# Kernel tuning notes

Measured on AMD Instinct MI355X. Metric: run time of the kernel, lower is better.

Reference implementation:

```python
"""One inference step (DEPTH layers) of a hybrid parallel-branch decoder trunk.

Each layer (sandwich-normalised, NoPE):
  h = RMSNorm(x)
  [q | k | v | B | C | u | gate_logits] = h @ w_in          (one combined input projection)
  attention branch: sliding-window (128) GQA with learned per-head sinks -> @ w_attn_o (to D_MODEL)
  conv branch:      B * conv3(C * u) (causal depthwise width-3)      -> @ w_conv_o (to D_MODEL)
  merged = sigmoid(g_attn) * attn_branch + sigmoid(g_conv) * conv_branch
  x = x + RMSNorm(merged @ w_out)
  x = x + RMSNorm(W_down relu(W_up RMSNorm(x))^2)

Inputs:
  x_prompt   (BATCH, SEQ, D_MODEL)          positions 0..SEQ-1
  x_sample   (DEC_BATCH, DEC_SEQ, D_MODEL)  positions PAST_LEN..PAST_LEN+DEC_SEQ-1
  cache_k    (DEPTH, DEC_BATCH, CACHE_LEN, N_KV_HEADS, HEAD_DIM)  keys of the last CACHE_LEN positions
  cache_v    (DEPTH, DEC_BATCH, CACHE_LEN, N_KV_HEADS, HEAD_DIM)
  state_conv (DEPTH, DEC_BATCH, CONV_WIDTH-1, CONV_DIM)           last 2 conv-input rows
  weights stacked along a leading DEPTH axis.
Returns the tuple:
  (y_prompt (BATCH, SEQ, D_MODEL),
   y_sample (DEC_BATCH, DEC_SEQ, D_MODEL),
   new_k_prompt (DEPTH, BATCH, CACHE_LEN, N_KV_HEADS, HEAD_DIM),
   new_v_prompt (DEPTH, BATCH, CACHE_LEN, N_KV_HEADS, HEAD_DIM),
   new_conv_prompt (DEPTH, BATCH, CONV_WIDTH-1, CONV_DIM),
   new_k_sample (DEPTH, DEC_BATCH, CACHE_LEN, N_KV_HEADS, HEAD_DIM),
   new_v_sample (DEPTH, DEC_BATCH, CACHE_LEN, N_KV_HEADS, HEAD_DIM),
   new_conv_sample (DEPTH, DEC_BATCH, CONV_WIDTH-1, CONV_DIM))
"""
import jax, jax.numpy as jnp
from jax import lax

D_MODEL = 1024
BATCH = 8
SEQ = 2048
DEPTH = 2
DEC_BATCH = 128
DEC_SEQ = 8
PAST_LEN = 8192

HEAD_DIM = 64
N_HEADS = 8
N_KV_HEADS = 2
GROUP = N_HEADS // N_KV_HEADS
ATTN_DIM = N_HEADS * HEAD_DIM
KV_DIM = N_KV_HEADS * HEAD_DIM
WINDOW = 128
BLOCK = WINDOW
CONV_DIM = D_MODEL // 2
CONV_WIDTH = 3
D_FF = 4 * D_MODEL
N_BRANCH = 2
IN_DIM = ATTN_DIM + 2 * KV_DIM + 3 * CONV_DIM + N_BRANCH * D_MODEL
CACHE_LEN = min(WINDOW, PAST_LEN)
EPS = 1e-6


def rms_norm(x, g):
    xf = x.astype(jnp.float32)
    y = xf * lax.rsqrt(jnp.mean(xf * xf, axis=-1, keepdims=True) + EPS)
    return (y * g.astype(jnp.float32)).astype(x.dtype)


def split_projection(z):
    outs = []
    off = 0
    for width in (ATTN_DIM, KV_DIM, KV_DIM, CONV_DIM, CONV_DIM, CONV_DIM, N_BRANCH * D_MODEL):
        outs.append(z[..., off:off + width])
        off += width
    return outs


def attend(q, k, v, mask, sinks):
    s = jnp.einsum('...qkgd,...skd->...kgqs', q, k).astype(jnp.float32) * (HEAD_DIM ** -0.5)
    s = jnp.where(mask, s, -jnp.inf)
    sink = jnp.broadcast_to(sinks.astype(jnp.float32)[:, :, None, None], s.shape[:-1] + (1,))
    p = jax.nn.softmax(jnp.concatenate([s, sink], axis=-1), axis=-1)[..., :-1]
    return jnp.einsum('...kgqs,...skd->...qkgd', p.astype(v.dtype), v)


def window_attention_prompt(q, k, v, sinks):
    n, s = q.shape[:2]
    nb = s // BLOCK
    qb = q.reshape(n, nb, BLOCK, N_KV_HEADS, GROUP, HEAD_DIM)

    def with_prev(t):
        tb = t.reshape(n, nb, BLOCK, N_KV_HEADS, HEAD_DIM)
        prev = jnp.pad(tb[:, :-1], ((0, 0), (1, 0), (0, 0), (0, 0), (0, 0)))
        return jnp.concatenate([prev, tb], axis=2)

    kk, vv = with_prev(k), with_prev(v)
    rel = jnp.arange(BLOCK)[:, None] + BLOCK - jnp.arange(2 * BLOCK)[None, :]
    band = (rel >= 0) & (rel < WINDOW)
    kpos = (jnp.arange(nb)[:, None] - 1) * BLOCK + jnp.arange(2 * BLOCK)[None, :]
    mask = (band[None] & (kpos >= 0)[:, None, :])[:, None, None]
    o = attend(qb, kk, vv, mask, sinks)
    return o.reshape(n, s, ATTN_DIM)


def window_attention_sample(q, k_new, v_new, k_buf, v_buf, sinks):
    n, t = q.shape[:2]
    l = k_buf.shape[1]
    kk = jnp.concatenate([k_buf, k_new], axis=1)
    vv = jnp.concatenate([v_buf, v_new], axis=1)
    rel = (l + jnp.arange(t))[:, None] - jnp.arange(l + t)[None, :]
    mask = (rel >= 0) & (rel < WINDOW)
    o = attend(q, kk, vv, mask, sinks)
    return o.reshape(n, t, ATTN_DIM), kk[:, t:], vv[:, t:]


def causal_short_conv(u, u_prev, w):
    t = u.shape[1]
    up = jnp.concatenate([u_prev, u], axis=1)
    z = w[0] * up[:, 0:t]
    for i in range(1, CONV_WIDTH):
        z = z + w[i] * up[:, i:i + t]
    return z, up[:, up.shape[1] - (CONV_WIDTH - 1):]


def decoder_layer(x, buf_k, buf_v, buf_conv, g_mix_pre, g_mix_post, g_mlp_pre, g_mlp_post,
                  w_in, attn_sinks, conv_w, w_attn_o, w_conv_o, w_out, w_up, w_down):
    n, t, _ = x.shape
    h = rms_norm(x, g_mix_pre)
    q, k, v, b_gate, c_gate, u_in, gate_logits = split_projection(h @ w_in)
    q = q.reshape(n, t, N_KV_HEADS, GROUP, HEAD_DIM)
    k = k.reshape(n, t, N_KV_HEADS, HEAD_DIM)
    v = v.reshape(n, t, N_KV_HEADS, HEAD_DIM)
    sinks = attn_sinks.reshape(N_KV_HEADS, GROUP)
    u = c_gate * u_in
    if buf_k is None:
        attn = window_attention_prompt(q, k, v, sinks)
        new_k = k[:, t - CACHE_LEN:]
        new_v = v[:, t - CACHE_LEN:]
        conv_prev = jnp.zeros((n, CONV_WIDTH - 1, CONV_DIM), u.dtype)
    else:
        attn, new_k, new_v = window_attention_sample(q, k, v, buf_k, buf_v, sinks)
        conv_prev = buf_conv
    z, new_conv = causal_short_conv(u, conv_prev, conv_w)
    attn_branch = attn @ w_attn_o
    conv_branch = (b_gate * z) @ w_conv_o
    gates = jax.nn.sigmoid(gate_logits).reshape(n, t, N_BRANCH, D_MODEL)
    mixed = (gates[..., 0, :] * attn_branch + gates[..., 1, :] * conv_branch) @ w_out
    x = x + rms_norm(mixed, g_mix_post)
    hm = rms_norm(x, g_mlp_pre)
    ff = jnp.square(jax.nn.relu(hm @ w_up)) @ w_down
    x = x + rms_norm(ff, g_mlp_post)
    return x, new_k, new_v, new_conv


def setup_inputs(seed: int = 0) -> dict:
    key = jax.random.key(seed)
    ks = jax.random.split(key, 20)
    f32 = jnp.float32

    def nrm(k, shape, scale):
        return jax.random.normal(k, shape, f32) * scale

    def gain(k):
        return 1.0 + 0.01 * jax.random.normal(k, (DEPTH, D_MODEL), f32)

    return {
        'x_prompt': nrm(ks[0], (BATCH, SEQ, D_MODEL), 1.0),
        'x_sample': nrm(ks[1], (DEC_BATCH, DEC_SEQ, D_MODEL), 1.0),
        'cache_k': nrm(ks[2], (DEPTH, DEC_BATCH, CACHE_LEN, N_KV_HEADS, HEAD_DIM), 1.0),
        'cache_v': nrm(ks[3], (DEPTH, DEC_BATCH, CACHE_LEN, N_KV_HEADS, HEAD_DIM), 1.0),
        'state_conv': nrm(ks[4], (DEPTH, DEC_BATCH, CONV_WIDTH - 1, CONV_DIM), 1.0),
        'g_mix_pre': gain(ks[5]),
        'g_mix_post': gain(ks[6]),
        'g_mlp_pre': gain(ks[7]),
        'g_mlp_post': gain(ks[8]),
        'w_in': nrm(ks[9], (DEPTH, D_MODEL, IN_DIM), D_MODEL ** -0.5),
        'attn_sinks': nrm(ks[10], (DEPTH, N_HEADS), 0.5),
        'conv_w': nrm(ks[11], (DEPTH, CONV_WIDTH, CONV_DIM), CONV_WIDTH ** -0.5),
        'w_attn_o': nrm(ks[12], (DEPTH, ATTN_DIM, D_MODEL), ATTN_DIM ** -0.5),
        'w_conv_o': nrm(ks[13], (DEPTH, CONV_DIM, D_MODEL), CONV_DIM ** -0.5),
        'w_out': nrm(ks[14], (DEPTH, D_MODEL, D_MODEL), D_MODEL ** -0.5),
        'w_up': nrm(ks[15], (DEPTH, D_MODEL, D_FF), D_MODEL ** -0.5),
        'w_down': nrm(ks[16], (DEPTH, D_FF, D_MODEL), D_FF ** -0.5),
    }


def reference(x_prompt, x_sample, cache_k, cache_v, state_conv, g_mix_pre, g_mix_post,
              g_mlp_pre, g_mlp_post, w_in, attn_sinks, conv_w, w_attn_o, w_conv_o, w_out,
              w_up, w_down):
    yp, ys = x_prompt, x_sample
    kp, vp, cp, kd, vd, cd = [], [], [], [], [], []
    for l in range(DEPTH):
        params = (g_mix_pre[l], g_mix_post[l], g_mlp_pre[l], g_mlp_post[l], w_in[l],
                  attn_sinks[l], conv_w[l], w_attn_o[l], w_conv_o[l], w_out[l], w_up[l], w_down[l])
        yp, nk, nv, nc = decoder_layer(yp, None, None, None, *params)
        kp.append(nk); vp.append(nv); cp.append(nc)
        ys, nk, nv, nc = decoder_layer(ys, cache_k[l], cache_v[l], state_conv[l], *params)
        kd.append(nk); vd.append(nv); cd.append(nc)
    new_k_prompt = jnp.stack(kp)
    new_v_prompt = jnp.stack(vp)
    new_conv_prompt = jnp.stack(cp)
    new_k_sample = jnp.stack(kd)
    new_v_sample = jnp.stack(vd)
    new_conv_sample = jnp.stack(cd)
    return (yp, ys, new_k_prompt, new_v_prompt, new_conv_prompt, new_k_sample, new_v_sample, new_conv_sample)
```

## Files before the change

kernel.hip:

```cpp
#include <hip/hip_runtime.h>
#include <hip/hip_cooperative_groups.h>
#include <cstdio>
#include <cstdint>
namespace cg = cooperative_groups;
namespace pg8 {
#define PG8_LAS __attribute__((address_space(3)))
typedef unsigned short bf16_t;
typedef short bf16x8 __attribute__((ext_vector_type(8)));
typedef float f32x4 __attribute__((ext_vector_type(4)));
typedef unsigned u32x4 __attribute__((ext_vector_type(4)));
constexpr int BM = 256, BK = 64, HALF = 128, HTB = HALF * BK * 2  , STAGE_BYTES = 8 * HTB, NXCD = 8, WGM = 8;

__host__ __device__ __forceinline__ int lds_byte(int r, int c) { const int st = (r >> 4) * 2 + (c >> 5), rr = r & 15, cc = c & 31, ob = rr * 64 + cc * 2; return st * 1024 + (ob ^ (((ob >> 9) & 1) << 5)); }
__host__ __device__ __forceinline__ void stage_rc(int b, int& R, int& C) { const int st = b / 1024, sb = b % 1024, swz = sb ^ (((sb >> 9) & 1) << 5); R = (st >> 1) * 16 + swz / 64; C = (st & 1) * 32 + (swz % 64) / 2; }
__host__ __device__ __forceinline__ int perm32(int rho) { const int n = rho >> 4, i = rho & 15; return 8 * (i >> 2) + 4 * n + (i & 3); }

struct Unit { int pm, pn, pa, pb, w, koff, nt; };
struct Gemm { const bf16_t* A; const bf16_t* Bt; int M, N, K; };

struct StaticOrder {
    int nM, nN, nwg, G, c;
    __host__ __device__ __forceinline__ void init(int M, int N, int G_, int c_) { nM = M / BM; nN = N / BM; nwg = nM * nN; G = G_; c = c_; }
    __host__ __device__ __forceinline__ bool next(int i, Unit& u) const {
        const long L = (long)i * G + c; if (L >= nwg) return false;
// ... 165 lines not shown
constexpr int NSL = 8;
static_assert(WS_W + W_END * 2 <= WS_Z && WS_Z + (size_t)M * ZP * 2 <= WS_S1 && WS_S1 + (size_t)M * DM * 2 <= WS_S2 && WS_S2 + (size_t)(M + 1024) * DM * 2 <= WS_END, "ws map");

constexpr int LDS_BYTES = 147456;
constexpr int NTHREADS = 512, NWAVES = 8;

__device__ __forceinline__ float bf2f(unsigned b) { return __uint_as_float(b << 16); }
typedef float f32x2_t __attribute__((ext_vector_type(2))); typedef __bf16 bf16x2_t __attribute__((ext_vector_type(2)));
__device__ __forceinline__ unsigned pk2(float lo, float hi) { const f32x2_t v = {lo, hi}; const bf16x2_t b = __builtin_convertvector(v, bf16x2_t); return __builtin_bit_cast(unsigned, b); }
__device__ __forceinline__ float wave_sum(float v) {
#pragma unroll
    for (int o = 1; o < 64; o <<= 1) v += __shfl_xor(v, o);
    return v;
}
__device__ __forceinline__ void unpack8(const u32x4 v, float (&f)[8]) {
    f[0] = bf2f(v.x & 0xffffu); f[1] = __uint_as_float(v.x & 0xffff0000u); f[2] = bf2f(v.y & 0xffffu); f[3] = __uint_as_float(v.y & 0xffff0000u);
    f[4] = bf2f(v.z & 0xffffu); f[5] = __uint_as_float(v.z & 0xffff0000u); f[6] = bf2f(v.w & 0xffffu); f[7] = __uint_as_float(v.w & 0xffff0000u);
}
__device__ __forceinline__ u32x4 pack8(const float (&f)[8]) { u32x4 w; w.x = pk2(f[0], f[1]); w.y = pk2(f[2], f[3]); w.z = pk2(f[4], f[5]); w.w = pk2(f[6], f[7]); return w; }
__device__ __forceinline__ float sigmoidf_fast(float x) { return __builtin_amdgcn_rcpf(1.0f + __builtin_amdgcn_exp2f(-x * LOG2E)); }

template <int MODE> struct Epi {
    static constexpr bool PERM = true, AFTER_DRAIN = false;
    bf16_t* O; int ldc; const float* r; const bf16_t* Z; float* part;
    __device__ __forceinline__ void operator()(const f32x4 (&acc)[2][2][4][2], const pg8::Unit& u, int wr, int wc, int fr, int fq) const {
        const int row0 = u.pm * 256 + wr * 64 + fr, col0 = u.pn * 256 + wc * 32 + 8 * fq;
#pragma unroll
        for (int ai = 0; ai < 2; ++ai)
#pragma unroll
            for (int m = 0; m < 4; ++m) {
                const int row = row0 + ai * 128 + m * 16;
                float rs = 1.f;
                if (MODE == 1 || MODE == 6) rs = r[row];
#pragma unroll
                for (int bj = 0; bj < 2; ++bj) {
                    const int col = col0 + bj * 128;
                    const f32x4 a0 = acc[ai][bj][m][0], a1 = acc[ai][bj][m][1];
                    float v[8] = {a0[0], a0[1], a0[2], a0[3], a1[0], a1[1], a1[2], a1[3]};
                    if (MODE == 4 && u.pm >= MP / 256) {
                        float* pd = part + ((size_t)u.w * MS + (row - MP)) * DM + col;
                        *(f32x4*)pd = a0; *(f32x4*)(pd + 4) = a1; continue; }
                    bf16_t* dst = O + (size_t)(row + ((MODE == 3 && u.pm >= MP / 256) ? u.w * MS : 0)) * ldc + col;
                    if (MODE == 1) {
#pragma unroll
                        for (int e = 0; e < 8; ++e) v[e] *= rs;
                        if (u.pn >= 9) {
#pragma unroll
                            for (int e = 0; e < 8; ++e) v[e] = sigmoidf_fast(v[e]);
                        }
                    } else if (MODE == 3) {
                        float gt[8]; unpack8(*(const u32x4*)(Z + (size_t)row * ZP + ZGA + u.w * 1024 + col), gt);
#pragma unroll
                        for (int e = 0; e < 8; ++e) v[e] *= gt[e];
                        if (u.w == 1 && u.pm < MP / 256) { float t[8]; unpack8(*(const u32x4*)dst, t);
#pragma unroll
                            for (int e = 0; e < 8; ++e) v[e] += t[e]; }
                    } else if (MODE == 6) {
#pragma unroll
                        for (int e = 0; e < 8; ++e) { const float q = fmaxf(v[e] * rs, 0.f); v[e] = q * q; }
                    }
                    *(u32x4*)dst = pack8(v);
                }
            }
    }
};

struct PairOrder {
    pg8::StaticOrder so; int c;
    __device__ __forceinline__ void init(int G_, int c_) { so.init(MP, DM, G_, c_); c = c_; }
    __device__ __forceinline__ bool next(int i, pg8::Unit& u) const {
        const int np = (so.nwg - c + so.G - 1) / so.G;
        pg8::Unit t; t.pm = 0; t.pn = 0; t.pa = 0; t.pb = 0; t.w = 0; t.koff = 0; t.nt = 0;
        bool ok;
        if (i < 2 * np) { ok = so.next(i >> 1, t); t.w = i & 1; }
        else { const int j = (i - 2 * np) * so.G + c; ok = j < 32; t.pm = MP / 256 + ((j >> 3) & 3); t.pn = (j >> 1) & 3; t.w = j & 1; }
        t.koff = 0; t.nt = 0; t.pa = t.w * (M / 256) + t.pm; t.pb = t.w * 4 + t.pn; u = t; return ok; }
    __device__ __forceinline__ void a_ready(const pg8::Unit&) const {}
    __device__ __forceinline__ void done(const pg8::Unit&) const {}
};
struct SliceOrder {
    pg8::StaticOrder so; int c, ntl, wrapk;
    __device__ __forceinline__ void init(int G_, int c_, int ntl_, int wrapk_) { so.init(MP, DM, G_, c_); c = c_; ntl = ntl_; wrapk = wrapk_; }
    __device__ __forceinline__ bool next(int i, pg8::Unit& u) const {
        const int nsl = (c < 16 * NSL) ? (16 * NSL - c + so.G - 1) / so.G : 0;
        pg8::Unit t; t.pm = 0; t.pn = 0; t.pa = 0; t.pb = 0; t.w = 0; t.koff = 0; t.nt = 0;
        bool ok;
        if (i < nsl) { const int j = i * so.G + c, tile = j / NSL, s = j % NSL, kt0 = s * ntl, src = kt0 / wrapk; ok = true;
            t.pm = MP / 256 + (tile >> 2); t.pn = tile & 3; t.w = s; t.pa = MP / 256 + src * 4 + (tile >> 2); t.pb = t.pn; t.koff = (kt0 % wrapk) * 128; t.nt = ntl; }
        else ok = so.next(i - nsl, t);
        u = t; return ok; }
    __device__ __forceinline__ void a_ready(const pg8::Unit&) const {}
    __device__ __forceinline__ void done(const pg8::Unit&) const {}
};

__device__ __forceinline__ void transpose_item(const float* W, const float* gk, int K, int N, bf16_t* WT, int row_off, LAS float* scr, int item, int lane) {
    const int nblk = N / 32, kb = item / nblk, nb = item % nblk, k0 = 64 * kb, n0 = 32 * nb;
    float wv[32];
#pragma unroll
    for (int i = 0; i < 32; ++i) { const int kk = 2 * i + (lane >> 5); wv[i] = W[(size_t)(k0 + kk) * N + n0 + (lane & 31)]; }
    if (gk) {
#pragma unroll
        for (int i = 0; i < 32; ++i) wv[i] *= gk[k0 + 2 * i + (lane >> 5)];
    }
#pragma unroll
    for (int i = 0; i < 32; ++i) { const int kk = 2 * i + (lane >> 5); scr[kk * 33 + (lane & 31)] = wv[i]; }
    asm volatile("s_waitcnt lgkmcnt(0)" ::: "memory");
    const int c = lane & 7;
#pragma unroll
    for (int j = 0; j < 4; ++j) { const int n = (lane >> 3) + 8 * j; const LAS float* s = scr + (8 * c) * 33 + n;
        u32x4 o; o.x = pk2(s[0 * 33], s[1 * 33]); o.y = pk2(s[2 * 33], s[3 * 33]); o.z = pk2(s[4 * 33], s[5 * 33]); o.w = pk2(s[6 * 33], s[7 * 33]);
        *(u32x4*)(WT + (size_t)(row_off + n0 + n) * K + k0 + 8 * c) = o; }
    asm volatile("s_waitcnt lgkmcnt(0)" ::: "memory");
}
struct Args { const float* in[17]; float* out; unsigned char* ws; };

__device__ __forceinline__ void convert_weights(const Args& a, int l, bf16_t* Wb, LAS unsigned char* lds, int gw, int NGW, int wave, int lane) {
    LAS float* scr = (LAS float*)(lds + wave * 16384);
    constexpr int I_IN = 16 * 136, I_AO = 8 * 32, I_CO = 8 * 32, I_OUT = 16 * 32, I_UP = 16 * 128, I_DN = 64 * 32;
    constexpr int NITEMS = I_IN + I_AO + I_CO + I_OUT + I_UP + I_DN;
    const float* w_in = a.in[9] + (size_t)l * DM * IN_DIM; const float* w_ao = a.in[12] + (size_t)l * ATT * DM; const float* w_co = a.in[13] + (size_t)l * CD * DM;
    const float* w_out = a.in[14] + (size_t)l * DM * DM; const float* w_up = a.in[15] + (size_t)l * DM * FF; const float* w_dn = a.in[16] + (size_t)l * FF * DM;
    const float* g_pre = a.in[5] + l * DM; const float* g_mlp = a.in[7] + l * DM;
    for (int it = gw; it < NITEMS; it += NGW) {
        int r = it;
        if (r < I_IN) { transpose_item(w_in, g_pre, DM, IN_DIM, Wb + W_IN, 0, scr, r, lane); continue; } r -= I_IN;
        if (r < I_AO) { transpose_item(w_ao, nullptr, ATT, DM, Wb + W_BR, 0, scr, r, lane); continue; } r -= I_AO;
        if (r < I_CO) { transpose_item(w_co, nullptr, CD, DM, Wb + W_BR, 1024, scr, r, lane); continue; } r -= I_CO;
        if (r < I_OUT) { transpose_item(w_out, nullptr, DM, DM, Wb + W_OUT, 0, scr, r, lane); continue; } r -= I_OUT;
        if (r < I_UP) { transpose_item(w_up, g_mlp, DM, FF, Wb + W_UP, 0, scr, r, lane); continue; } r -= I_UP;
        transpose_item(w_dn, nullptr, FF, DM, Wb + W_DN, 0, scr, r, lane);
    }
}

__device__ __forceinline__ void rows_prologue(const float* xp, const float* xs, bf16_t* xb, float* r, int gw, int NGW, int lane) {
    for (int row0 = gw; row0 < M; row0 += 4 * NGW) {
        f32x4 v[4][4];
#pragma unroll
        for (int b = 0; b < 4; ++b) { const int row = row0 + b * NGW;
            if (row < M) { const float* xr = (row < MP) ? xp + (size_t)row * DM : xs + (size_t)(row - MP) * DM;
#pragma unroll
                for (int j = 0; j < 4; ++j) v[b][j] = *(const f32x4*)(xr + 4 * lane + 256 * j); } }
#pragma unroll
        for (int b = 0; b < 4; ++b) { const int row = row0 + b * NGW;
            if (row < M) { float ss = 0.f;
#pragma unroll
                for (int j = 0; j < 4; ++j) ss += (v[b][j][0] * v[b][j][0] + v[b][j][1] * v[b][j][1]) + (v[b][j][2] * v[b][j][2] + v[b][j][3] * v[b][j][3]);
                ss = wave_sum(ss);
#pragma unroll
                for (int j = 0; j < 4; ++j) { u32x2 w; w.x = pk2(v[b][j][0], v[b][j][1]); w.y = pk2(v[b][j][2], v[b][j][3]); *(u32x2*)(xb + (size_t)row * DM + 4 * lane + 256 * j) = w; }
                if (lane == 0) r[row] = 1.0f / sqrtf(ss * (1.0f / DM) + EPS); } }
    }
}
constexpr int RB = 4;
__device__ __forceinline__ void rows_residual(const bf16_t* src, const float* part, const float* xin_p, const float* xin_s, const float* g, float* xout, bf16_t* xb, float* r, int gw, int NGW, int lane) {
    f32x4 gv[4];
#pragma unroll
    for (int j = 0; j < 4; ++j) gv[j] = *(const f32x4*)(g + 4 * lane + 256 * j);
    for (int row0 = gw; row0 < M; row0 += RB * NGW) {
        f32x4 s[RB][4], x[RB][4];
#pragma unroll
        for (int b = 0; b < RB; ++b) {
            const int row = row0 + b * NGW;
            if (row < M) {
                const float* xr = (row < MP) ? xin_p + (size_t)row * DM : xin_s + (size_t)(row - MP) * DM;
#pragma unroll
                for (int j = 0; j < 4; ++j) { x[b][j] = *(const f32x4*)(xr + 4 * lane + 256 * j);
                    if (row < MP) { const u32x2 w = *(const u32x2*)(src + (size_t)row * DM + 4 * lane + 256 * j);
                        s[b][j][0] = bf2f(w.x & 0xffffu); s[b][j][1] = __uint_as_float(w.x & 0xffff0000u); s[b][j][2] = bf2f(w.y & 0xffffu); s[b][j][3] = __uint_as_float(w.y & 0xffff0000u); }
                    else { const float* pp = part + (size_t)(row - MP) * DM + 4 * lane + 256 * j; s[b][j] = *(const f32x4*)pp;
#pragma unroll
                        for (int q = 1; q < NSL; ++q) s[b][j] += *(const f32x4*)(pp + (size_t)q * MS * DM); } }
            }
        }
#pragma unroll
        for (int b = 0; b < RB; ++b) {
            const int row = row0 + b * NGW;
            if (row < M) {
                float ss = 0.f;
#pragma unroll
                for (int j = 0; j < 4; ++j) ss += (s[b][j][0] * s[b][j][0] + s[b][j][1] * s[b][j][1]) + (s[b][j][2] * s[b][j][2] + s[b][j][3] * s[b][j][3]);
                ss = wave_sum(ss);
                const float rm = 1.0f / sqrtf(ss * (1.0f / DM) + EPS);
                float s2 = 0.f;
#pragma unroll
                for (int j = 0; j < 4; ++j) { x[b][j] = x[b][j] + s[b][j] * rm * gv[j]; s2 += (x[b][j][0] * x[b][j][0] + x[b][j][1] * x[b][j][1]) + (x[b][j][2] * x[b][j][2] + x[b][j][3] * x[b][j][3]); }
                s2 = wave_sum(s2);
#pragma unroll
                for (int j = 0; j < 4; ++j) { *(f32x4*)(xout + (size_t)row * DM + 4 * lane + 256 * j) = x[b][j];
                    u32x2 w; w.x = pk2(x[b][j][0], x[b][j][1]); w.y = pk2(x[b][j][2], x[b][j][3]); *(u32x2*)(xb + (size_t)row * DM + 4 * lane + 256 * j) = w; }
                if (lane == 0) r[row] = 1.0f / sqrtf(s2 * (1.0f / DM) + EPS);
            }
        }
    }
}

constexpr int KS_STRIDE = 72, VT_STRIDE = 264;
constexpr int VT_OFF = 256 * KS_STRIDE * 2;
constexpr float SC_L2 = 0.125f * LOG2E;

template <bool SAMPLE>
__device__ __forceinline__ void attn_qtile(const LAS unsigned char* lds, const bf16_t* Z, bf16_t* AO, int qrow, int head, int iq, int tb, bool has_prev, float sink_l2, int lane) {
    const int q = lane & 15, g = lane >> 4;
    const bf16x8 qf0 = *(const bf16x8*)(Z + (size_t)qrow * ZP + ZQ + head * 64 + 8 * g);
    const bf16x8 qf1 = *(const bf16x8*)(Z + (size_t)qrow * ZP + ZQ + head * 64 + 32 + 8 * g);
    f32x4 s[10];
    const LAS unsigned char* kbase = lds + ((tb * 16 + q) * KS_STRIDE + 8 * g) * 2;
    const int lo1 = (!SAMPLE && !has_prev && iq < 127) ? 128 : iq + 1;
    const unsigned span = (unsigned)(iq + 128 - lo1);
    const int d0 = tb * 16 + 4 * g - lo1;
    float mx = sink_l2;
#pragma unroll
    for (int t = 0; t < 10; ++t) {
        const bf16x8 a0 = *(const LAS bf16x8*)(kbase + t * 16 * KS_STRIDE * 2);
        const bf16x8 a1 = *(const LAS bf16x8*)(kbase + t * 16 * KS_STRIDE * 2 + 64);
        f32x4 z = {0.f, 0.f, 0.f, 0.f};
        z = __builtin_amdgcn_mfma_f32_16x16x32_bf16(a0, qf0, z, 0, 0, 0);
        z = __builtin_amdgcn_mfma_f32_16x16x32_bf16(a1, qf1, z, 0, 0, 0);
#pragma unroll
        for (int j = 0; j < 4; ++j) {
            const bool vis = (unsigned)(d0 + t * 16 + j) <= span;
            const float v = vis ? z[j] * SC_L2 : -INFINITY;
            z[j] = v; mx = fmaxf(mx, v);
        }
        s[t] = z;
    }
    mx = fmaxf(mx, __shfl_xor(mx, 16)); mx = fmaxf(mx, __shfl_xor(mx, 32));
    float sum = 0.f;
#pragma unroll
    for (int t = 0; t < 10; ++t)
#pragma unroll
        for (int j = 0; j < 4; ++j) { const float p = __builtin_amdgcn_exp2f(s[t][j] - mx); s[t][j] = p; sum += p; }
    sum += __shfl_xor(sum, 16); sum += __shfl_xor(sum, 32);
    sum += __builtin_amdgcn_exp2f(sink_l2 - mx);
    const float inv = 1.0f / sum;
    bf16x8 pf[5];
#pragma unroll
    for (int c = 0; c < 5; ++c) {
        u32x4 w; w.x = pk2(s[2 * c][0] * inv, s[2 * c][1] * inv); w.y = pk2(s[2 * c][2] * inv, s[2 * c][3] * inv);
        w.z = pk2(s[2 * c + 1][0] * inv, s[2 * c + 1][1] * inv); w.w = pk2(s[2 * c + 1][2] * inv, s[2 * c + 1][3] * inv);
        pf[c] = __builtin_bit_cast(bf16x8, w);
    }
    f32x4 o[4];
#pragma unroll
    for (int dt = 0; dt < 4; ++dt) o[dt] = (f32x4){0.f, 0.f, 0.f, 0.f};
    const LAS unsigned char* vbase = lds + VT_OFF + (q * VT_STRIDE + tb * 16 + 4 * g) * 2;
#pragma unroll
    for (int c = 0; c < 5; ++c)
#pragma unroll
        for (int dt = 0; dt < 4; ++dt) {
            const u32x2 lo = *(const LAS u32x2*)(vbase + dt * 16 * VT_STRIDE * 2 + c * 64);
            const u32x2 hi = *(const LAS u32x2*)(vbase + dt * 16 * VT_STRIDE * 2 + c * 64 + 32);
            const u32x4 av = {lo.x, lo.y, hi.x, hi.y};
            o[dt] = __builtin_amdgcn_mfma_f32_16x16x32_bf16(__builtin_bit_cast(bf16x8, av), pf[c], o[dt], 0, 0, 0);
        }
#pragma unroll
    for (int dt = 0; dt < 4; ++dt) { u32x2 w; w.x = pk2(o[dt][0], o[dt][1]); w.y = pk2(o[dt][2], o[dt][3]);
        *(u32x2*)(AO + (size_t)qrow * ATT + head * 64 + dt * 16 + 4 * g) = w; }
}

__device__ __forceinline__ void lds_put_kv(LAS unsigned char* lds, int key, int ch, u32x4 kv, u32x4 vv) {
    *(LAS u32x4*)(lds + key * (KS_STRIDE * 2) + ch * 16) = kv;
    LAS unsigned short* vt = (LAS unsigned short*)(lds + VT_OFF) + (ch * 8) * VT_STRIDE + key;
    vt[0 * VT_STRIDE] = (unsigned short)(vv.x & 0xffffu); vt[1 * VT_STRIDE] = (unsigned short)(vv.x >> 16);
    vt[2 * VT_STRIDE] = (unsigned short)(vv.y & 0xffffu); vt[3 * VT_STRIDE] = (unsigned short)(vv.y >> 16);
    vt[4 * VT_STRIDE] = (unsigned short)(vv.z & 0xffffu); vt[5 * VT_STRIDE] = (unsigned short)(vv.z >> 16);
    vt[6 * VT_STRIDE] = (unsigned short)(vv.w & 0xffffu); vt[7 * VT_STRIDE] = (unsigned short)(vv.w >> 16);
}
__device__ __forceinline__ void store8f(float* dst, const u32x4 v) { float f[8]; unpack8(v, f); *(f32x4*)dst = (f32x4){f[0], f[1], f[2], f[3]}; *(f32x4*)(dst + 4) = (f32x4){f[4], f[5], f[6], f[7]}; }

__device__ __forceinline__ void attn_prompt_unit(const Args& a, int l, int unit, const bf16_t* Z, bf16_t* AO, LAS unsigned char* lds, int tid, int wave, int lane) {
    const int b = unit >> 5, qb = (unit >> 1) & 15, kvh = unit & 1;
    const int rowbase = b * SEQ + qb * 128;
    const bool has_prev = qb > 0;
#pragma unroll
    for (int i = 0; i < 4; ++i) {
        const int item = tid + NTHREADS * i, key = item >> 3, ch = item & 7;
        u32x4 kv = {0u, 0u, 0u, 0u}, vv = {0u, 0u, 0u, 0u};
        if (has_prev || key >= 128) {
            const bf16_t* zr = Z + (size_t)(rowbase - 128 + key) * ZP + kvh * 64 + ch * 8;
            kv = *(const u32x4*)(zr + ZK); vv = *(const u32x4*)(zr + ZV);
            if (qb == 15 && key >= 128) {
                const size_t o = (((size_t)(l * NBATCH + b) * 128 + (key - 128)) * 2 + kvh) * 64 + ch * 8;
                store8f(a.out + O_KP + o, kv); store8f(a.out + O_VP + o, vv);
            }
        }
        lds_put_kv(lds, key, ch, kv, vv);
    }
    __syncthreads();
    const int hh = wave >> 1, half = wave & 1, head = kvh * 4 + hh;
    const float sink_l2 = a.in[10][l * 8 + head] * LOG2E;
#pragma unroll 1
    for (int qt = 0; qt < 4; ++qt) {
        const int iq0 = half * 64 + qt * 16, iq = iq0 + (lane & 15);
        attn_qtile<false>(lds, Z, AO, rowbase + iq, head, iq, (iq0 >> 4) & ~1, has_prev, sink_l2, lane);
    }
    __syncthreads();
}
__device__ __forceinline__ void attn_sample_unit(const Args& a, int l, int unit, const bf16_t* Z, bf16_t* AO, LAS unsigned char* lds, int tid, int wave, int lane) {
    const int n = unit >> 1, kvh = unit & 1;
    const float* ck = a.in[2] + ((size_t)(l * DBATCH + n) * 128) * 128 + kvh * 64;
    const float* cv = a.in[3] + ((size_t)(l * DBATCH + n) * 128) * 128 + kvh * 64;
#pragma unroll
    for (int i = 0; i < 3; ++i) {
        const int item = tid + NTHREADS * i, key = item >> 3, ch = item & 7;
        if (item < 160 * 8) {
            u32x4 kv = {0u, 0u, 0u, 0u}, vv = {0u, 0u, 0u, 0u};
            const size_t o = (((size_t)(l * DBATCH + n) * 128 + (key - 8)) * 2 + kvh) * 64 + ch * 8;
            if (key < 128) {
                const f32x4 k0 = *(const f32x4*)(ck + (size_t)key * 128 + ch * 8), k1 = *(const f32x4*)(ck + (size_t)key * 128 + ch * 8 + 4);
                const f32x4 v0 = *(const f32x4*)(cv + (size_t)key * 128 + ch * 8), v1 = *(const f32x4*)(cv + (size_t)key * 128 + ch * 8 + 4);
                kv = (u32x4){pk2(k0[0], k0[1]), pk2(k0[2], k0[3]), pk2(k1[0], k1[1]), pk2(k1[2], k1[3])};
                vv = (u32x4){pk2(v0[0], v0[1]), pk2(v0[2], v0[3]), pk2(v1[0], v1[1]), pk2(v1[2], v1[3])};
                if (key >= 8) { *(f32x4*)(a.out + O_KS + o) = k0; *(f32x4*)(a.out + O_KS + o + 4) = k1; *(f32x4*)(a.out + O_VS + o) = v0; *(f32x4*)(a.out + O_VS + o + 4) = v1; }
            } else if (key < 136) {
                const bf16_t* zr = Z + (size_t)(MP + n * DSEQ + (key - 128)) * ZP + kvh * 64 + ch * 8;
                kv = *(const u32x4*)(zr + ZK); vv = *(const u32x4*)(zr + ZV);
                store8f(a.out + O_KS + o, kv); store8f(a.out + O_VS + o, vv);
            }
            lds_put_kv(lds, key, ch, kv, vv);
        }
    }
    __syncthreads();
    if (wave < 2) {
        const int q = lane & 15, head = kvh * 4 + wave * 2 + (q >> 3), t = q & 7;
        const float sink_l2 = a.in[10][l * 8 + head] * LOG2E;
        attn_qtile<true>(lds, Z, AO, MP + n * DSEQ + t, head, t, 0, true, sink_l2, lane);
    }
    __syncthreads();
}

__device__ __forceinline__ void conv_phase(const Args& a, int l, const bf16_t* Z, bf16_t* BZ, int gtid, int nth) {
    const float* cw = a.in[11] + (size_t)l * 3 * CD;
    for (int item = gtid; item < (M / 4) * 64; item += nth) {
        const int row0 = (item >> 6) * 4, c0 = (item & 63) * 8;
        const bool smp = row0 >= MP;
        const int t0 = smp ? ((row0 - MP) & 7) : (row0 & (SEQ - 1));
        const int n = smp ? ((row0 - MP) >> 3) : (row0 >> 11);
        const bf16_t* zr = Z + (size_t)row0 * ZP + c0;
        u32x4 rB[4], rC[6], rU[6];
#pragma unroll
        for (int i = 0; i < 4; ++i) { rB[i] = *(const u32x4*)(zr + (size_t)i * ZP + ZB); rC[i + 2] = *(const u32x4*)(zr + (size_t)i * ZP + ZC); rU[i + 2] = *(const u32x4*)(zr + (size_t)i * ZP + ZU); }
        float up[6][8];
        if (t0 > 0) {
#pragma unroll
            for (int i = 0; i < 2; ++i) { rC[i] = *(const u32x4*)(zr - (size_t)(2 - i) * ZP + ZC); rU[i] = *(const u32x4*)(zr - (size_t)(2 - i) * ZP + ZU); }
#pragma unroll
            for (int i = 0; i < 2; ++i) { float cv[8], uv[8]; unpack8(rC[i], cv); unpack8(rU[i], uv);
#pragma unroll
                for (int e = 0; e < 8; ++e) up[i][e] = cv[e] * uv[e]; }
        } else if (smp) {
#pragma unroll
            for (int i = 0; i < 2; ++i) { const float* sp = a.in[4] + ((size_t)(l * DBATCH + n) * 2 + i) * CD + c0;
#pragma unroll
                for (int e = 0; e < 8; ++e) up[i][e] = sp[e]; }
        } else {
#pragma unroll
            for (int i = 0; i < 2; ++i)
#pragma unroll
                for (int e = 0; e < 8; ++e) up[i][e] = 0.f;
        }
#pragma unroll
        for (int i = 2; i < 6; ++i) { float cv[8], uv[8]; unpack8(rC[i], cv); unpack8(rU[i], uv);
#pragma unroll
            for (int e = 0; e < 8; ++e) up[i][e] = cv[e] * uv[e]; }
        float w0[8], w1[8], w2[8];
#pragma unroll
        for (int e = 0; e < 8; ++e) { w0[e] = cw[c0 + e]; w1[e] = cw[CD + c0 + e]; w2[e] = cw[2 * CD + c0 + e]; }
        const int tl = smp ? DSEQ : SEQ;
#pragma unroll
        for (int i = 0; i < 4; ++i) {
            float bv[8], o[8]; unpack8(rB[i], bv);
#pragma unroll
            for (int e = 0; e < 8; ++e) o[e] = bv[e] * (w0[e] * up[i][e] + w1[e] * up[i + 1][e] + w2[e] * up[i + 2][e]);
            *(u32x4*)(BZ + (size_t)(row0 + i) * CD + c0) = pack8(o);
            if (i >= 2 && t0 + 4 == tl) {
                float* dst = smp ? a.out + O_CS + ((size_t)(l * DBATCH + n) * 2 + (i - 2)) * CD + c0 : a.out + O_CP + ((size_t)(l * NBATCH + n) * 2 + (i - 2)) * CD + c0;
                *(f32x4*)dst = (f32x4){up[i + 2][0], up[i + 2][1], up[i + 2][2], up[i + 2][3]}; *(f32x4*)(dst + 4) = (f32x4){up[i + 2][4], up[i + 2][5], up[i + 2][6], up[i + 2][7]};
            }
        }
    }
}

#define RLX_AGENT __ATOMIC_RELAXED, __HIP_MEMORY_SCOPE_AGENT
#define XB_TMO      128
#define XB_XCNT(j)  (256  + 64 * (j))
#define XB_XSUB(j)  (1280 + 64 * (j))
#define XB_XGEN(j)  (2304 + 64 * (j))
#define XB_TOP      3328
#define XB_TOPGEN   3392
#define XCD_BAR_WORDS 3456
#define XB_SPIN_CAP (1u << 18)

__device__ __forceinline__ unsigned xb_ld(unsigned* p)              { return __hip_atomic_load(p, __ATOMIC_RELAXED, __HIP_MEMORY_SCOPE_AGENT); }
__device__ __forceinline__ unsigned xb_add(unsigned* p, unsigned v) { return __hip_atomic_fetch_add(p, v, __ATOMIC_RELAXED, __HIP_MEMORY_SCOPE_AGENT); }
__device__ __forceinline__ unsigned xb_xcc_id() { return (unsigned)__builtin_amdgcn_s_getreg((3 << 11) | 20) & 0xFu; }
#define XB_SPIN(cond, bar) do { unsigned _sp = 0; while (cond) { __builtin_amdgcn_s_sleep(1); \
    if ((++_sp & 255u) == 0u) { if (xb_ld(&(bar)[XB_TMO])) break; if (_sp > XB_SPIN_CAP) { atomicAdd(&(bar)[XB_TMO], 1u); break; } } } } while (0)

struct XcdBarrier {
    unsigned* bar; unsigned x;
    volatile LAS unsigned* st;
};

__device__ __forceinline__ XcdBarrier xcd_barrier_post(unsigned* bar, volatile LAS unsigned* st) {
    XcdBarrier b; b.bar = bar; b.x = xb_xcc_id(); b.st = st;
    if (threadIdx.x == 0) (void)xb_add(&bar[XB_XCNT(b.x)], 1u);
    return b;
}
__device__ __forceinline__ void xcd_barrier_complete(unsigned* bar, unsigned x, unsigned& nloc, unsigned& nx) {
    const unsigned G = gridDim.x * gridDim.y * gridDim.z;
    unsigned sum, cnt, mine, sp = 0u;
    for (;;) {
        sum = 0u; cnt = 0u; mine = 0u;
#pragma unroll
        for (unsigned j = 0; j < 16; ++j) { const unsigned c = xb_ld(&bar[XB_XCNT(j)]); sum += c; cnt += (c > 0u) ? 1u : 0u; mine = (j == x) ? c : mine; }
        if (sum == G) break;
        __builtin_amdgcn_s_sleep(1);
        if ((++sp & 255u) == 0u) { if (xb_ld(&bar[XB_TMO])) break; if (sp > XB_SPIN_CAP) { atomicAdd(&bar[XB_TMO], 1u); break; } }
    }
    nloc = mine > 0u ? mine : 1u; nx = cnt > 0u ? cnt : 1u;
}

__device__ __forceinline__ void xcd_barrier(const XcdBarrier& b) {
    asm volatile("s_waitcnt vmcnt(0)" ::: "memory");
    __syncthreads();
    if (threadIdx.x == 0) {
        unsigned* bar = b.bar;
        __builtin_amdgcn_s_waitcnt(0);
        unsigned nloc = b.st[0], nx = b.st[1];
        if (nloc == 0u) { xcd_barrier_complete(bar, b.x, nloc, nx); b.st[0] = nloc; b.st[1] = nx; }
        const unsigned old = xb_add(&bar[XB_XSUB(b.x)], 1u);
        const unsigned gen = old / nloc;
        if (old + 1u == (gen + 1u) * nloc) {
            __builtin_amdgcn_fence(__ATOMIC_RELEASE, "agent");
            asm volatile("s_waitcnt vmcnt(0)" ::: "memory");
            const unsigned og = xb_add(&bar[XB_TOP], 1u);
            const unsigned tg = og / nx;
            if (og + 1u == (tg + 1u) * nx) xb_add(&bar[XB_TOPGEN], 1u);
            else XB_SPIN(xb_ld(&bar[XB_TOPGEN]) == tg, bar);
            __builtin_amdgcn_fence(__ATOMIC_ACQUIRE, "agent");
            xb_add(&bar[XB_XGEN(b.x)], 1u);
            asm volatile("s_waitcnt vmcnt(0)" ::: "memory");
        } else {
            XB_SPIN(xb_ld(&bar[XB_XGEN(b.x)]) == gen, bar);
            __builtin_amdgcn_fence(__ATOMIC_ACQUIRE, "agent");
            asm volatile("s_waitcnt vmcnt(0)" ::: "memory");
        }
    }
    __syncthreads();
}
__device__ __forceinline__ Args fresh_args() {
#if defined(__HIP_DEVICE_COMPILE__)
    const CAS unsigned long long* p = (const CAS unsigned long long*)__builtin_amdgcn_kernarg_segment_ptr(); asm volatile("" : "+s"(p));
    Args a;
#pragma unroll
    for (int i = 0; i < 17; ++i) a.in[i] = (const float*)p[i];
    a.out = (float*)p[17]; a.ws = (unsigned char*)p[18];
    return a;
#else
    return Args{};
#endif
}
__global__ void __launch_bounds__(NTHREADS, 2) fwd_megakernel(Args a_unused) {
    extern __shared__ __attribute__((aligned(16))) unsigned char lds_raw[];
    LAS unsigned char* lds = (LAS unsigned char*)lds_raw;
    cg::grid_group grid = cg::this_grid();
    const int G = gridDim.x, bx = blockIdx.x, NGW = G * NWAVES;
#define FRESH() int tid = threadIdx.x; asm volatile("" : "+v"(tid)); const int lane = tid & 63, wave = __builtin_amdgcn_readfirstlane(tid >> 6), gw = bx * NWAVES + wave; (void)lane; (void)gw
#define PTRS() const Args a = fresh_args(); unsigned char* ws = a.ws; \
    float* R = (float*)(ws + WS_R); bf16_t* Wb = (bf16_t*)(ws + WS_W); bf16_t* Z = (bf16_t*)(ws + WS_Z); bf16_t* S1 = (bf16_t*)(ws + WS_S1); bf16_t* S2 = (bf16_t*)(ws + WS_S2); float* Y = a.out + O_Y; \
    (void)R; (void)Wb; (void)Z; (void)S1; (void)S2; (void)Y

    volatile LAS unsigned* bst = (volatile LAS unsigned*)(lds + 131072 + 64);
    { FRESH(); PTRS(); unsigned* barw = (unsigned*)(ws + WS_BAR);
      if (tid < 2) bst[tid] = 0u;
      if (bx == 0) for (int i = tid; i < XCD_BAR_WORDS; i += NTHREADS) __hip_atomic_store(barw + i, 0u, RLX_AGENT);
      for (int rep_ = 0; rep_ < 1 + ((REPMASK >> 6) & 1); ++rep_) convert_weights(a, 0, Wb, lds, gw, NGW, wave, lane);
      for (int rep_ = 0; rep_ < 1 + ((REPMASK >> 7) & 1); ++rep_) rows_prologue(a.in[0], a.in[1], S2, R, gw, NGW, lane); }
    grid.sync();
    XcdBarrier xbar;
    { PTRS(); xbar = xcd_barrier_post((unsigned*)(ws + WS_BAR), bst); }
#define GSYNC() do { XcdBarrier xb_ = xbar; asm volatile("" : "+s"(xb_.bar), "+s"(xb_.x)); xcd_barrier(xb_); } while (0)

#pragma unroll 1
    for (int l = 0; l < DEPTH; ++l) {
        for (int rep_ = 0; rep_ < 1 + ((REPMASK >> 0) & 1); ++rep_) {
            PTRS();
            pg8::Gemm g{l == 0 ? S2 : S1, Wb + W_IN, M, IN_DIM, DM}; pg8::StaticOrder S; S.init(M, IN_DIM, G, bx);
            Epi<1> E{Z, ZP, R, Z, nullptr};
            pg8::gemm_phase<Epi<1>, pg8::StaticOrder, true, true>(lds, g, S, E);
            GSYNC();
        }
        for (int rep_ = 0; rep_ < 1 + ((REPMASK >> 1) & 1); ++rep_) {
            FRESH(); PTRS();
            for (int u = bx; u < NBATCH * 16 * 2; u += G) attn_prompt_unit(a, l, u, Z, S1, lds, tid, wave, lane);
            for (int u = bx; u < DBATCH * 2; u += G) attn_sample_unit(a, l, u, Z, S1, lds, tid, wave, lane);
            conv_phase(a, l, Z, S1 + (size_t)M * ATT, bx * NTHREADS + tid, G * NTHREADS);
            GSYNC();
        }
        for (int rep_ = 0; rep_ < 1 + ((REPMASK >> 2) & 1); ++rep_) {
            PTRS();
            pg8::Gemm g{S1, Wb + W_BR, 2 * M, 2048, 512}; PairOrder S; S.init(G, bx);
            Epi<3> E{S2, DM, R, Z, nullptr};
            pg8::gemm_phase<Epi<3>, PairOrder, true, true>(lds, g, S, E);
            GSYNC();
        }
        for (int rep_ = 0; rep_ < 1 + ((REPMASK >> 3) & 1); ++rep_) {
            PTRS();
            pg8::Gemm g{S2, Wb + W_OUT, M, DM, DM}; SliceOrder S; S.init(G, bx, 32 / NSL, 16);
            Epi<4> E{S1, DM, R, Z, (float*)Z};
            pg8::gemm_phase<Epi<4>, SliceOrder, true, true>(lds, g, S, E);
            GSYNC();
        }
        { FRESH(); PTRS(); rows_residual(S1, (const float*)Z, l == 0 ? a.in[0] : Y, l == 0 ? a.in[1] : Y + (size_t)MP * DM, a.in[6] + l * DM, Y, S2, R, gw, NGW, lane); }
        GSYNC();
        for (int rep_ = 0; rep_ < 1 + ((REPMASK >> 4) & 1); ++rep_) {
            PTRS();
            pg8::Gemm g{S2, Wb + W_UP, M, FF, DM}; pg8::StaticOrder S; S.init(M, FF, G, bx);
            Epi<6> E{Z, FF, R, Z, nullptr};
            pg8::gemm_phase<Epi<6>, pg8::StaticOrder, true, true>(lds, g, S, E);
            GSYNC();
        }
        for (int rep_ = 0; rep_ < 1 + ((REPMASK >> 5) & 1); ++rep_) {
            PTRS();
            pg8::Gemm g{Z, Wb + W_DN, M, DM, FF}; SliceOrder S; S.init(G, bx, 64 / NSL, 64);
            Epi<4> E{S1, DM, R, Z, (float*)S2};
            pg8::gemm_phase<Epi<4>, SliceOrder, true, true>(lds, g, S, E);
            GSYNC();
        }
        { FRESH(); PTRS(); rows_residual(S1, (const float*)S2, Y, Y + (size_t)MP * DM, a.in[8] + l * DM, Y, S1, R, gw, NGW, lane);
          if (l + 1 < DEPTH) for (int rep_ = 0; rep_ < 1 + ((REPMASK >> 6) & 1); ++rep_) convert_weights(a, l + 1, Wb, lds, gw, NGW, wave, lane); }
        if (l + 1 < DEPTH) GSYNC();
    }
}

extern "C" void kernel_launch(void* const* d_in, const int* in_sizes, int n_in, void* d_out, int out_size, void* d_ws, size_t ws_size, hipStream_t stream) {
    static int grid = 0;
    if (grid == 0) {
        if (n_in != 17 || ws_size < WS_END) { fprintf(stderr, "kernel_launch: unexpected n_in %d / ws_size %zu (need %zu)\n", n_in, ws_size, (size_t)WS_END); grid = -1; return; }
        int dev = 0, cus = 0, per_cu = 0;
        hipGetDevice(&dev);
        hipDeviceGetAttribute(&cus, hipDeviceAttributeMultiprocessorCount, dev);
        if (hipFuncSetAttribute((const void*)fwd_megakernel, hipFuncAttributeMaxDynamicSharedMemorySize, LDS_BYTES) != hipSuccess) fprintf(stderr, "kernel_launch: hipFuncSetAttribute failed\n");
        if (hipOccupancyMaxActiveBlocksPerMultiprocessor(&per_cu, (const void*)fwd_megakernel, NTHREADS, LDS_BYTES) != hipSuccess || per_cu < 1) { fprintf(stderr, "kernel_launch: occupancy query gave %d\n", per_cu); per_cu = 1; }
        (void)hipGetLastError();
        grid = cus * per_cu;
    }
    if (grid < 0) return;
    Args a{};
    for (int i = 0; i < 17; ++i) a.in[i] = (const float*)d_in[i];
    a.out = (float*)d_out; a.ws = (unsigned char*)d_ws;
    void* args[] = {&a};
    hipError_t e = hipLaunchCooperativeKernel((const void*)fwd_megakernel, dim3(grid), dim3(NTHREADS), args, LDS_BYTES, stream);
    if (e != hipSuccess) fprintf(stderr, "cooperative launch failed: %s (grid %d)\n", hipGetErrorString(e), grid);
}
```

Baseline: 1.453 ms.

## Keep residual stream in bf16 between layers, write fp32 output only at end

The residual activations are now kept only as bf16 in scratch regions carved out of the output buffer, and fp32 rows are written only in the final layer. The separate bf16 copies for GEMM inputs are dropped, and the RMS statistic is computed from the rounded values. This cuts fp32 read and write traffic in the row-residual passes and removes an extra copy. In exchange the residual path loses precision between layers, and the final layer needs an extra grid sync because its scratch buffers alias the output.

```diff
diff --git a/kernel.hip b/kernel.hip
--- a/kernel.hip
+++ b/kernel.hip
@@ -341,19 +341,22 @@
     }
 }
 constexpr int RB = 4;
-__device__ __forceinline__ void rows_residual(const bf16_t* src, const float* part, const float* xin_p, const float* xin_s, const float* g, float* xout, bf16_t* xb, float* r, int gw, int NGW, int lane) {
+template <bool XF32, bool WY>
+__device__ __forceinline__ void rows_residual(const bf16_t* src, const float* part, const float* xin_p, const float* xin_s, const bf16_t* xin_b, const float* g, float* yout, bf16_t* xb, float* r, int rb, int re, int gw, int NGW, int lane) {
     f32x4 gv[4];
 #pragma unroll
     for (int j = 0; j < 4; ++j) gv[j] = *(const f32x4*)(g + 4 * lane + 256 * j);
-    for (int row0 = gw; row0 < M; row0 += RB * NGW) {
+    for (int row0 = rb + gw; row0 < re; row0 += RB * NGW) {
         f32x4 s[RB][4], x[RB][4];
 #pragma unroll
         for (int b = 0; b < RB; ++b) {
             const int row = row0 + b * NGW;
-            if (row < M) {
-                const float* xr = (row < MP) ? xin_p + (size_t)row * DM : xin_s + (size_t)(row - MP) * DM;
-#pragma unroll
-                for (int j = 0; j < 4; ++j) { x[b][j] = *(const f32x4*)(xr + 4 * lane + 256 * j);
+            if (row < re) {
+#pragma unroll
+                for (int j = 0; j < 4; ++j) {
+                    if (XF32) { const float* xr = (row < MP) ? xin_p + (size_t)row * DM : xin_s + (size_t)(row - MP) * DM; x[b][j] = *(const f32x4*)(xr + 4 * lane + 256 * j); }
+                    else { const u32x2 w = *(const u32x2*)(xin_b + (size_t)row * DM + 4 * lane + 256 * j);
+                        x[b][j][0] = bf2f(w.x & 0xffffu); x[b][j][1] = __uint_as_float(w.x & 0xffff0000u); x[b][j][2] = bf2f(w.y & 0xffffu); x[b][j][3] = __uint_as_float(w.y & 0xffff0000u); }
                     if (row < MP) { const u32x2 w = *(const u32x2*)(src + (size_t)row * DM + 4 * lane + 256 * j);
                         s[b][j][0] = bf2f(w.x & 0xffffu); s[b][j][1] = __uint_as_float(w.x & 0xffff0000u); s[b][j][2] = bf2f(w.y & 0xffffu); s[b][j][3] = __uint_as_float(w.y & 0xffff0000u); }
                     else { const float* pp = part + (size_t)(row - MP) * DM + 4 * lane + 256 * j; s[b][j] = *(const f32x4*)pp;
@@ -364,20 +367,26 @@
 #pragma unroll
         for (int b = 0; b < RB; ++b) {
             const int row = row0 + b * NGW;
-            if (row < M) {
+            if (row < re) {
                 float ss = 0.f;
 #pragma unroll
                 for (int j = 0; j < 4; ++j) ss += (s[b][j][0] * s[b][j][0] + s[b][j][1] * s[b][j][1]) + (s[b][j][2] * s[b][j][2] + s[b][j][3] * s[b][j][3]);
                 ss = wave_sum(ss);
                 const float rm = 1.0f / sqrtf(ss * (1.0f / DM) + EPS);
-                float s2 = 0.f;
-#pragma unroll
-                for (int j = 0; j < 4; ++j) { x[b][j] = x[b][j] + s[b][j] * rm * gv[j]; s2 += (x[b][j][0] * x[b][j][0] + x[b][j][1] * x[b][j][1]) + (x[b][j][2] * x[b][j][2] + x[b][j][3] * x[b][j][3]); }
-                s2 = wave_sum(s2);
-#pragma unroll
-                for (int j = 0; j < 4; ++j) { *(f32x4*)(xout + (size_t)row * DM + 4 * lane + 256 * j) = x[b][j];
-                    u32x2 w; w.x = pk2(x[b][j][0], x[b][j][1]); w.y = pk2(x[b][j][2], x[b][j][3]); *(u32x2*)(xb + (size_t)row * DM + 4 * lane + 256 * j) = w; }
-                if (lane == 0) r[row] = 1.0f / sqrtf(s2 * (1.0f / DM) + EPS);
+#pragma unroll
+                for (int j = 0; j < 4; ++j) x[b][j] = x[b][j] + s[b][j] * rm * gv[j];
+                if (WY) {
+#pragma unroll
+                    for (int j = 0; j < 4; ++j) *(f32x4*)(yout + (size_t)row * DM + 4 * lane + 256 * j) = x[b][j];
+                } else {
+                    float s2 = 0.f;
+#pragma unroll
+                    for (int j = 0; j < 4; ++j) { u32x2 w; w.x = pk2(x[b][j][0], x[b][j][1]); w.y = pk2(x[b][j][2], x[b][j][3]); *(u32x2*)(xb + (size_t)row * DM + 4 * lane + 256 * j) = w;
+                        const float q0 = bf2f(w.x & 0xffffu), q1 = __uint_as_float(w.x & 0xffff0000u), q2 = bf2f(w.y & 0xffffu), q3 = __uint_as_float(w.y & 0xffff0000u);
+                        s2 += (q0 * q0 + q1 * q1) + (q2 * q2 + q3 * q3); }
+                    s2 = wave_sum(s2);
+                    if (lane == 0) r[row] = 1.0f / sqrtf(s2 * (1.0f / DM) + EPS);
+                }
             }
         }
     }
@@ -657,8 +666,8 @@
     const int G = gridDim.x, bx = blockIdx.x, NGW = G * NWAVES;
 #define FRESH() int tid = threadIdx.x; asm volatile("" : "+v"(tid)); const int lane = tid & 63, wave = __builtin_amdgcn_readfirstlane(tid >> 6), gw = bx * NWAVES + wave; (void)lane; (void)gw
 #define PTRS() const Args a = fresh_args(); unsigned char* ws = a.ws; \
-    float* R = (float*)(ws + WS_R); bf16_t* Wb = (bf16_t*)(ws + WS_W); bf16_t* Z = (bf16_t*)(ws + WS_Z); bf16_t* S1 = (bf16_t*)(ws + WS_S1); bf16_t* S2 = (bf16_t*)(ws + WS_S2); float* Y = a.out + O_Y; \
-    (void)R; (void)Wb; (void)Z; (void)S1; (void)S2; (void)Y
+    float* R = (float*)(ws + WS_R); bf16_t* Wb = (bf16_t*)(ws + WS_W); bf16_t* Z = (bf16_t*)(ws + WS_Z); bf16_t* S1 = (bf16_t*)(ws + WS_S1); bf16_t* S2 = (bf16_t*)(ws + WS_S2); float* Y = a.out + O_Y; bf16_t* YA = (bf16_t*)Y; bf16_t* YB = YA + (size_t)M * DM; \
+    (void)R; (void)Wb; (void)Z; (void)S1; (void)S2; (void)Y; (void)YA; (void)YB
 
     volatile LAS unsigned* bst = (volatile LAS unsigned*)(lds + 131072 + 64);
     { FRESH(); PTRS(); unsigned* barw = (unsigned*)(ws + WS_BAR);
@@ -675,7 +684,7 @@
     for (int l = 0; l < DEPTH; ++l) {
         for (int rep_ = 0; rep_ < 1 + ((REPMASK >> 0) & 1); ++rep_) {
             PTRS();
-            pg8::Gemm g{l == 0 ? S2 : S1, Wb + W_IN, M, IN_DIM, DM}; pg8::StaticOrder S; S.init(M, IN_DIM, G, bx);
+            pg8::Gemm g{l == 0 ? S2 : YB, Wb + W_IN, M, IN_DIM, DM}; pg8::StaticOrder S; S.init(M, IN_DIM, G, bx);
             Epi<1> E{Z, ZP, R, Z, nullptr};
             pg8::gemm_phase<Epi<1>, pg8::StaticOrder, true, true>(lds, g, S, E);
             GSYNC();
@@ -701,11 +710,13 @@
             pg8::gemm_phase<Epi<4>, SliceOrder, true, true>(lds, g, S, E);
             GSYNC();
         }
-        { FRESH(); PTRS(); rows_residual(S1, (const float*)Z, l == 0 ? a.in[0] : Y, l == 0 ? a.in[1] : Y + (size_t)MP * DM, a.in[6] + l * DM, Y, S2, R, gw, NGW, lane); }
+        { FRESH(); PTRS();
+          if (l == 0) rows_residual<true, false>(S1, (const float*)Z, a.in[0], a.in[1], nullptr, a.in[6] + l * DM, nullptr, YA, R, 0, M, gw, NGW, lane);
+          else        rows_residual<false, false>(S1, (const float*)Z, nullptr, nullptr, YB, a.in[6] + l * DM, nullptr, S2, R, 0, M, gw, NGW, lane); }
         GSYNC();
         for (int rep_ = 0; rep_ < 1 + ((REPMASK >> 4) & 1); ++rep_) {
             PTRS();
-            pg8::Gemm g{S2, Wb + W_UP, M, FF, DM}; pg8::StaticOrder S; S.init(M, FF, G, bx);
+            pg8::Gemm g{l == 0 ? YA : S2, Wb + W_UP, M, FF, DM}; pg8::StaticOrder S; S.init(M, FF, G, bx);
             Epi<6> E{Z, FF, R, Z, nullptr};
             pg8::gemm_phase<Epi<6>, pg8::StaticOrder, true, true>(lds, g, S, E);
             GSYNC();
@@ -713,13 +724,19 @@
         for (int rep_ = 0; rep_ < 1 + ((REPMASK >> 5) & 1); ++rep_) {
             PTRS();
             pg8::Gemm g{Z, Wb + W_DN, M, DM, FF}; SliceOrder S; S.init(G, bx, 64 / NSL, 64);
-            Epi<4> E{S1, DM, R, Z, (float*)S2};
+            Epi<4> E{S1, DM, R, Z, l == 0 ? (float*)S2 : (float*)YA};
             pg8::gemm_phase<Epi<4>, SliceOrder, true, true>(lds, g, S, E);
             GSYNC();
         }
-        { FRESH(); PTRS(); rows_residual(S1, (const float*)S2, Y, Y + (size_t)MP * DM, a.in[8] + l * DM, Y, S1, R, gw, NGW, lane);
-          if (l + 1 < DEPTH) for (int rep_ = 0; rep_ < 1 + ((REPMASK >> 6) & 1); ++rep_) convert_weights(a, l + 1, Wb, lds, gw, NGW, wave, lane); }
-        if (l + 1 < DEPTH) GSYNC();
+        if (l + 1 < DEPTH) {
+            { FRESH(); PTRS(); rows_residual<false, false>(S1, (const float*)S2, nullptr, nullptr, YA, a.in[8] + l * DM, nullptr, YB, R, 0, M, gw, NGW, lane);
+              for (int rep_ = 0; rep_ < 1 + ((REPMASK >> 6) & 1); ++rep_) convert_weights(a, l + 1, Wb, lds, gw, NGW, wave, lane); }
+            GSYNC();
+        } else {
+            { FRESH(); PTRS(); rows_residual<false, true>(S1, (const float*)YA, nullptr, nullptr, S2, a.in[8] + l * DM, Y, nullptr, nullptr, MP, M, gw, NGW, lane); }
+            GSYNC();
+            { FRESH(); PTRS(); rows_residual<false, true>(S1, nullptr, nullptr, nullptr, S2, a.in[8] + l * DM, Y, nullptr, nullptr, 0, MP, gw, NGW, lane); }
+        }
     }
 }
 
```

Measured after the change: 1.400 ms. 1.04x faster.
